# Kernel optimization log

Measured on AMD Instinct MI355X. Metric: run time of the kernel, lower is better.

## Reference

```python
"""One post-norm (DeepNorm) layer of a bidirectional hybrid encoder trunk.

The layer has a single mixer sub-layer with two parallel token-mixer branches.
Both branches read the same normalised residual stream through ONE combined
input projection whose columns are partitioned among:
  * branch A: multi-head latent attention (DeepSeek-V3 style: low-rank query,
    low-rank compressed KV, decoupled shared rotary key), dense and
    bidirectional, swept in 128-query blocks;
  * branch B: dilated sliding-window attention (LongNet-style mixture of
    dilations). Three head groups use (window, dilation) = (128,1), (512,4),
    (2048,16). Each query attends to itself and to keys gathered by stride at
    distances d, 2d, ... up to window/2 on each side. The groups' outputs are
    combined per position by their softmax denominators. T5 relative-position
    bias (32 log-spaced buckets per head, one table shared by all layers) is
    added to these logits;
  * a SiLU gate path per branch (Mamba-block-style widening);
  * a per-channel sigmoid merge gate per branch (Griffin-style merge).
Each branch is projected to D_MODEL, the branches are merged by their sigmoid
gates, and one output projection follows. Residual update:
  x <- LayerNorm(alpha * x + sublayer(x)),  alpha = (2*DEPTH)^(1/4).

Inputs:  x (BATCH, SEQ, D_MODEL) float32 plus parameters (see setup_inputs).
Output:  (BATCH, SEQ, D_MODEL).
"""
import math
import jax, jax.numpy as jnp
from jax import lax
import numpy as np

D_MODEL = 4096
BATCH = 1
SEQ = 8192
DEPTH = 1

MLA_HEADS = 16
Q_LORA_RANK = 1024
KV_LORA_RANK = 512
QK_NOPE_DIM = 128
QK_ROPE_DIM = 64
QK_HEAD_DIM = QK_NOPE_DIM + QK_ROPE_DIM
V_HEAD_DIM = 128
MLA_WIDTH = MLA_HEADS * V_HEAD_DIM
ROPE_THETA = 10000.0
Q_BLOCK = 128

DIL_GROUPS = ((128, 1), (512, 4), (2048, 16))
N_DIL_GROUPS = 3
DSWA_HEADS_PER_GROUP = 8
DSWA_HEADS = N_DIL_GROUPS * DSWA_HEADS_PER_GROUP
DSWA_HEAD_DIM = 128
DSWA_QKV_WIDTH = DSWA_HEADS * DSWA_HEAD_DIM
DSWA_WIDTH = DSWA_HEADS_PER_GROUP * DSWA_HEAD_DIM

REL_BUCKETS = 32
REL_MAX_DISTANCE = 1024

DEEPNORM_ALPHA = (2.0 * DEPTH) ** 0.25
DEEPNORM_BETA = (8.0 * DEPTH) ** -0.25
LN_EPS = 1e-5
RMS_EPS = 1e-6
NEG_INF = -1e30

IN_SPLITS = (
    Q_LORA_RANK,
    KV_LORA_RANK + QK_ROPE_DIM,
    DSWA_QKV_WIDTH,
    DSWA_QKV_WIDTH,
    DSWA_QKV_WIDTH,
    MLA_WIDTH,
    DSWA_WIDTH,
    D_MODEL,
    D_MODEL,
)
IN_WIDTH = sum(IN_SPLITS)
IN_OFFSETS = tuple(int(v) for v in np.cumsum(IN_SPLITS)[:-1])
DSWA_V_START = IN_OFFSETS[3]
DSWA_V_END = IN_OFFSETS[4]


def layer_norm(x, g, b):
    xf = x.astype(jnp.float32)
    mu = jnp.mean(xf, axis=-1, keepdims=True)
    xc = xf - mu
    var = jnp.mean(xc * xc, axis=-1, keepdims=True)
    return (xc * lax.rsqrt(var + LN_EPS) * g.astype(jnp.float32) + b.astype(jnp.float32)).astype(x.dtype)


def rms_norm(x, g):
    xf = x.astype(jnp.float32)
    y = xf * lax.rsqrt(jnp.mean(xf * xf, axis=-1, keepdims=True) + RMS_EPS)
    return (y * g.astype(jnp.float32)).astype(x.dtype)


def rope(t, cos, sin):
    half = t.shape[-1] // 2
    t1 = t[..., :half].astype(jnp.float32)
    t2 = t[..., half:].astype(jnp.float32)
    return jnp.concatenate([t1 * cos - t2 * sin, t2 * cos + t1 * sin], axis=-1).astype(t.dtype)


def t5_bucket(rel):
    nb = REL_BUCKETS // 2
    max_exact = nb // 2
    n = jnp.abs(rel)
    nf = jnp.maximum(n, 1).astype(jnp.float32)
    large = max_exact + (jnp.log(nf / max_exact) / math.log(REL_MAX_DISTANCE / max_exact)
                         * (nb - max_exact)).astype(jnp.int32)
    large = jnp.minimum(large, nb - 1)
    return jnp.where(rel > 0, nb, 0) + jnp.where(n < max_exact, n, large)


def mla_attention(q_a, kv_a, q_a_norm_g, w_q_b, kv_a_norm_g, w_kv_b):
    B, S, _ = q_a.shape
    q = (rms_norm(q_a, q_a_norm_g) @ w_q_b).reshape(B, S, MLA_HEADS, QK_HEAD_DIM)
    q_nope, q_pe = q[..., :QK_NOPE_DIM], q[..., QK_NOPE_DIM:]
    c_kv, k_pe = kv_a[..., :KV_LORA_RANK], kv_a[..., KV_LORA_RANK:]
    kv = (rms_norm(c_kv, kv_a_norm_g) @ w_kv_b).reshape(B, S, MLA_HEADS, QK_NOPE_DIM + V_HEAD_DIM)
    k_nope, v = kv[..., :QK_NOPE_DIM], kv[..., QK_NOPE_DIM:]

    pos = jnp.arange(S, dtype=jnp.float32)
    inv_freq = 1.0 / (ROPE_THETA ** (jnp.arange(0, QK_ROPE_DIM, 2, dtype=jnp.float32) / QK_ROPE_DIM))
    ang = pos[:, None] * inv_freq[None, :]
    cos, sin = jnp.cos(ang), jnp.sin(ang)
    q_pe = rope(q_pe, cos[None, :, None, :], sin[None, :, None, :])
    k_pe = rope(k_pe, cos[None], sin[None])

    scale = QK_HEAD_DIM ** -0.5
    n_blk = S // Q_BLOCK

    def to_blocks(t):
        return jnp.moveaxis(t.reshape(B, n_blk, Q_BLOCK, t.shape[2], t.shape[3]), 1, 0)

    def attend(blk):
        qn_b, qp_b = blk
        s = (jnp.einsum('bqhd,bkhd->bhqk', qn_b, k_nope)
             + jnp.einsum('bqhd,bkd->bhqk', qp_b, k_pe)).astype(jnp.float32) * scale
        p = jax.nn.softmax(s, axis=-1)
        return jnp.einsum('bhqk,bkhd->bqhd', p.astype(v.dtype), v)

    o = lax.map(attend, (to_blocks(q_nope), to_blocks(q_pe)))
    return jnp.moveaxis(o, 0, 1).reshape(B, S, MLA_WIDTH)


def dilated_band_attention(q, k, v, bias_tab, window, dil):
    B, S, H, Dh = q.shape
    half = window // (2 * dil)
    L = -(-S // (half * dil)) * half
    nb = L // half
    Sp = L * dil
    pad = ((0, 0), (0, Sp - S), (0, 0), (0, 0))

    def to_res(t):
        return jnp.pad(t, pad).reshape(B, L, dil, H, Dh).transpose(0, 2, 1, 3, 4)

    def band(t):
        widths = [(0, 0), (0, 0), (half, half)] + [(0, 0)] * (t.ndim - 3)
        tb = jnp.pad(t, widths).reshape(t.shape[:2] + (nb + 2, half) + t.shape[3:])
        return jnp.concatenate([tb[:, :, :-2], tb[:, :, 1:-1], tb[:, :, 2:]], axis=3)

    qr = to_res(q).reshape(B, dil, nb, half, H, Dh)
    kb = band(to_res(k))
    vb = band(to_res(v))
    valid = (jnp.arange(Sp) < S).reshape(L, dil).T[None]
    kvalid = band(valid)

    steps = jnp.arange(3 * half)[None, :] - half - jnp.arange(half)[:, None]
    in_band = jnp.abs(steps) <= half
    bias = jnp.transpose(bias_tab[t5_bucket(steps * dil)], (2, 0, 1)).astype(jnp.float32)

    s = jnp.einsum('brnqhd,brnkhd->brnhqk', qr, kb).astype(jnp.float32) * (Dh ** -0.5) + bias
    mask = in_band & kvalid[:, :, :, None, None, :]
    s = jnp.where(mask, s, NEG_INF)
    m = jnp.max(s, axis=-1, keepdims=True)
    p = jnp.exp(s - m)
    den = jnp.sum(p, axis=-1, keepdims=True)
    o = jnp.einsum('brnhqk,brnkhd->brnqhd', (p / den).astype(v.dtype), vb)
    lse = (m + jnp.log(den))[..., 0]

    o = o.reshape(B, dil, L, H, Dh).transpose(0, 2, 1, 3, 4).reshape(B, Sp, H, Dh)[:, :S]
    lse = lse.transpose(0, 1, 2, 4, 3).reshape(B, dil, L, H).transpose(0, 2, 1, 3).reshape(B, Sp, H)[:, :S]
    return o, lse


def dilated_mixture(dq, dk, dv, rel_bias):
    B, S, _ = dq.shape
    q = dq.reshape(B, S, DSWA_HEADS, DSWA_HEAD_DIM)
    k = dk.reshape(B, S, DSWA_HEADS, DSWA_HEAD_DIM)
    v = dv.reshape(B, S, DSWA_HEADS, DSWA_HEAD_DIM)
    outs, lses = [], []
    for g, (window, dil) in enumerate(DIL_GROUPS):
        hs = slice(g * DSWA_HEADS_PER_GROUP, (g + 1) * DSWA_HEADS_PER_GROUP)
        o, lse = dilated_band_attention(q[:, :, hs], k[:, :, hs], v[:, :, hs], rel_bias[:, hs], window, dil)
        outs.append(o)
        lses.append(lse)
    w = jax.nn.softmax(jnp.stack(lses, axis=0), axis=0)
    mix = jnp.sum(w[..., None] * jnp.stack(outs, axis=0).astype(jnp.float32), axis=0)
    return mix.astype(dq.dtype).reshape(B, S, DSWA_WIDTH)


def setup_inputs(seed: int = 0) -> dict:
    key = jax.random.key(seed)
    ks = jax.random.split(key, 16)
    f32 = jnp.float32
    x = jax.random.normal(ks[0], (BATCH, SEQ, D_MODEL), f32)
    emb_ln_g = 1.0 + 0.02 * jax.random.normal(ks[1], (D_MODEL,), f32)
    emb_ln_b = 0.02 * jax.random.normal(ks[2], (D_MODEL,), f32)
    rel_bias = 0.5 * jax.random.normal(ks[3], (REL_BUCKETS, DSWA_HEADS), f32)
    col_scale = jnp.ones((IN_WIDTH,), f32).at[DSWA_V_START:DSWA_V_END].set(DEEPNORM_BETA)
    w_in = jax.random.normal(ks[4], (DEPTH, D_MODEL, IN_WIDTH), f32) * (D_MODEL ** -0.5) * col_scale
    q_a_norm_g = 1.0 + 0.02 * jax.random.normal(ks[5], (DEPTH, Q_LORA_RANK), f32)
    w_q_b = jax.random.normal(ks[6], (DEPTH, Q_LORA_RANK, MLA_HEADS * QK_HEAD_DIM), f32) * (Q_LORA_RANK ** -0.5)
    kv_a_norm_g = 1.0 + 0.02 * jax.random.normal(ks[7], (DEPTH, KV_LORA_RANK), f32)
    kv_col_scale = jnp.tile(jnp.concatenate([jnp.ones((QK_NOPE_DIM,), f32),
                                             jnp.full((V_HEAD_DIM,), DEEPNORM_BETA, f32)]), MLA_HEADS)
    w_kv_b = (jax.random.normal(ks[8], (DEPTH, KV_LORA_RANK, MLA_HEADS * (QK_NOPE_DIM + V_HEAD_DIM)), f32)
              * (KV_LORA_RANK ** -0.5) * kv_col_scale)
    w_o_mla = jax.random.normal(ks[9], (DEPTH, MLA_WIDTH, D_MODEL), f32) * (MLA_WIDTH ** -0.5) * DEEPNORM_BETA
    w_o_dswa = jax.random.normal(ks[10], (DEPTH, DSWA_WIDTH, D_MODEL), f32) * (DSWA_WIDTH ** -0.5) * DEEPNORM_BETA
    w_out = jax.random.normal(ks[11], (DEPTH, D_MODEL, D_MODEL), f32) * (D_MODEL ** -0.5) * DEEPNORM_BETA
    ln_g = 1.0 + 0.02 * jax.random.normal(ks[12], (DEPTH, D_MODEL), f32)
    ln_b = 0.02 * jax.random.normal(ks[13], (DEPTH, D_MODEL), f32)
    return {"x": x, "emb_ln_g": emb_ln_g, "emb_ln_b": emb_ln_b, "rel_bias": rel_bias,
            "w_in": w_in, "q_a_norm_g": q_a_norm_g, "w_q_b": w_q_b, "kv_a_norm_g": kv_a_norm_g,
            "w_kv_b": w_kv_b, "w_o_mla": w_o_mla, "w_o_dswa": w_o_dswa, "w_out": w_out,
            "ln_g": ln_g, "ln_b": ln_b}


def reference(x, emb_ln_g, emb_ln_b, rel_bias, w_in, q_a_norm_g, w_q_b, kv_a_norm_g,
              w_kv_b, w_o_mla, w_o_dswa, w_out, ln_g, ln_b):
    h = layer_norm(x, emb_ln_g, emb_ln_b)
    for l in range(DEPTH):
        proj = h @ w_in[l]
        q_a, kv_a, dq, dk, dv, g_mla, g_dswa, r_mla, r_dswa = jnp.split(proj, IN_OFFSETS, axis=-1)
        a = mla_attention(q_a, kv_a, q_a_norm_g[l], w_q_b[l], kv_a_norm_g[l], w_kv_b[l])
        y_mla = (a * jax.nn.silu(g_mla)) @ w_o_mla[l]
        b = dilated_mixture(dq, dk, dv, rel_bias)
        y_dswa = (b * jax.nn.silu(g_dswa)) @ w_o_dswa[l]
        merged = jax.nn.sigmoid(r_mla) * y_mla + jax.nn.sigmoid(r_dswa) * y_dswa
        out = merged @ w_out[l]
        h = layer_norm(DEEPNORM_ALPHA * h + out, ln_g[l], ln_b[l])
    return h
```

## Files before the change

kernel.hip:

```cpp
#include <hip/hip_runtime.h>
#include <hip/hip_cooperative_groups.h>
#include <cstdio>
#include <cstdint>
#include <cmath>
namespace cg = cooperative_groups;

constexpr int SEQ = 8192, DM = 4096;
constexpr int LDP = 22272;
constexpr int C_QA = 0, C_CKV = 1024, C_DQ = 1536, C_DK = 4608, C_DV = 7680, C_GMLA = 10752, C_GDSWA = 12800, C_RMLA = 13824, C_RDSWA = 17920, C_KPE = 22016;
constexpr int IN_W = 22080;
constexpr float LOG2E = 1.4426950408889634f;
constexpr float QS_D = 0.08838834764831845f * LOG2E;
constexpr float QS_M = 0.07216878364870323f * LOG2E;
constexpr float ALPHA = 1.189207115002721f;
constexpr float LN_EPS = 1e-5f, RMS_EPS = 1e-6f;
constexpr float Q8_SC = 64.f, K8_SC = 16.f, V8_SC = 64.f;
constexpr float A_SC = 256.f, B_SC = 128.f, T_SC = 512.f, W_OM_SC = 1024.f, W_OD_SC = 1024.f, W_OUT_SC = 2048.f;

__device__ __forceinline__ int opaque_tid() { int t = threadIdx.x; asm volatile("" : "+v"(t)); return t; }

namespace pg8 {
#define PG8_LAS __attribute__((address_space(3)))
typedef unsigned short bf16_t;
typedef short bf16x8 __attribute__((ext_vector_type(8)));
typedef float f32x4 __attribute__((ext_vector_type(4)));
typedef unsigned u32x4 __attribute__((ext_vector_type(4)));
constexpr int BM = 256, BK = 64, HALF = 128, HTB = HALF * BK * 2  , STAGE_BYTES = 8 * HTB, NXCD = 8, WGM = 8;

__host__ __device__ __forceinline__ int lds_byte(int r, int c) { const int st = (r >> 4) * 2 + (c >> 5), rr = r & 15, cc = c & 31, ob = rr * 64 + cc * 2; return st * 1024 + (ob ^ (((ob >> 9) & 1) << 5)); }
__host__ __device__ __forceinline__ void stage_rc(int b, int& R, int& C) { const int st = b / 1024, sb = b % 1024, swz = sb ^ (((sb >> 9) & 1) << 5); R = (st >> 1) * 16 + swz / 64; C = (st & 1) * 32 + (swz % 64) / 2; }
__host__ __device__ __forceinline__ int perm32(int rho) { const int n = rho >> 4, i = rho & 15; return 8 * (i >> 2) + 4 * n + (i & 3); }

struct Unit { int pm, pn; };
struct Gemm { const bf16_t* A; const bf16_t* Bt; int M, N, K, lda, ldb; };

struct StaticOrder {
    int nM, nN, nwg, G, c;
    __host__ __device__ void init(int M, int N, int G_, int c_) { nM = M / BM; nN = N / BM; nwg = nM * nN; G = G_; c = c_; }
    __host__ __device__ bool next(int i, Unit& u) const {
        const long L = (long)i * G + c; if (L >= nwg) return false;
        int wgid = (int)L; { const int q = nwg / NXCD, r = nwg % NXCD, xcd = wgid % NXCD, off = wgid / NXCD; wgid = (xcd < r ? xcd * (q + 1) : r * (q + 1) + (xcd - r) * q) + off; }
        const int nig = WGM * nN, gid = wgid / nig, fm = gid * WGM, gsz = (nM - fm) < WGM ? (nM - fm) : WGM;
        u.pm = fm + ((wgid % nig) % gsz); u.pn = (wgid % nig) / gsz; return true;
    }
    __device__ __forceinline__ void a_ready(const Unit&) const {}
    __device__ __forceinline__ void done(const Unit&) const {}
};


typedef float f32x2 __attribute__((ext_vector_type(2))); typedef __bf16 bf16x2_t __attribute__((ext_vector_type(2)));
typedef int i32x4 __attribute__((ext_vector_type(4))); typedef int i32x8 __attribute__((ext_vector_type(8)));
__device__ __forceinline__ i32x8 cat8(bf16x8 a, bf16x8 b) { return __builtin_shufflevector(__builtin_bit_cast(i32x4, a), __builtin_bit_cast(i32x4, b), 0, 1, 2, 3, 4, 5, 6, 7); }
__device__ __forceinline__ unsigned cvt_pk_bf16(float lo, float hi) { f32x2 v = {lo, hi}; bf16x2_t b = __builtin_convertvector(v, bf16x2_t); return __builtin_bit_cast(unsigned, b); }
typedef int i32x2 __attribute__((ext_vector_type(2)));
__device__ __forceinline__ int cvt4_fp8(float a, float b, float c, float d) { a = __builtin_amdgcn_fmed3f(a, -440.f, 440.f); b = __builtin_amdgcn_fmed3f(b, -440.f, 440.f); c = __builtin_amdgcn_fmed3f(c, -440.f, 440.f); d = __builtin_amdgcn_fmed3f(d, -440.f, 440.f);
    int r = __builtin_amdgcn_cvt_pk_fp8_f32(a, b, 0, false); return __builtin_amdgcn_cvt_pk_fp8_f32(c, d, r, true); }
__device__ __forceinline__ float bflo(unsigned w) { return __uint_as_float(w << 16); }
__device__ __forceinline__ float bfhi(unsigned w) { return __uint_as_float(w & 0xffff0000u); }
__device__ __forceinline__ float sigm(float x) { return __builtin_amdgcn_rcpf(1.f + __builtin_amdgcn_exp2f(-x * 1.4426950408889634f)); }
__device__ __forceinline__ u32x4 pack8(const f32x4 v0, const f32x4 v1) { u32x4 w; w.x = cvt_pk_bf16(v0[0], v0[1]); w.y = cvt_pk_bf16(v0[2], v0[3]); w.z = cvt_pk_bf16(v1[0], v1[1]); w.w = cvt_pk_bf16(v1[2], v1[3]); return w; }
__device__ __forceinline__ void rope8(f32x4& v0, f32x4& v1, const f32x4 cs0, const f32x4 cs1) {
    const float a0 = v0[0] * cs0[0] - v0[1] * cs0[1], b0 = v0[1] * cs0[0] + v0[0] * cs0[1];
    const float a1 = v0[2] * cs0[2] - v0[3] * cs0[3], b1 = v0[3] * cs0[2] + v0[2] * cs0[3];
    const float a2 = v1[0] * cs1[0] - v1[1] * cs1[1], b2 = v1[1] * cs1[0] + v1[0] * cs1[1];
    const float a3 = v1[2] * cs1[2] - v1[3] * cs1[3], b3 = v1[3] * cs1[2] + v1[2] * cs1[3];
    v0 = (f32x4){a0, b0, a1, b1}; v1 = (f32x4){a2, b2, a3, b3};
}

struct EpiProj {
    static constexpr bool PERM = true, AFTER_DRAIN = false;
    bf16_t* proj; bf16_t* kpe; float* rss_q; float* rss_kv; const float* rope; float osc;
    template <int ACT> __device__ __forceinline__ void body(const f32x4 (&acc)[2][2][4][2], const Unit& u, int wr, int wc, int fr, int fq, float sc, float* rss) const {
        const int row0 = u.pm * BM + wr * 64 + fr, col0 = u.pn * BM + wc * 32 + 8 * fq;
#pragma unroll
        for (int ai = 0; ai < 2; ++ai)
#pragma unroll
            for (int m = 0; m < 4; ++m) { const int row = row0 + ai * HALF + m * 16; bf16_t* rowp = proj + (size_t)row * LDP + col0; float ss = 0.f;
#pragma unroll
                for (int bj = 0; bj < 2; ++bj) { f32x4 v0 = acc[ai][bj][m][0] * sc, v1 = acc[ai][bj][m][1] * sc;
                    if (ACT == 1) {
#pragma unroll
                        for (int e = 0; e < 4; ++e) { v0[e] = v0[e] * sigm(v0[e]); v1[e] = v1[e] * sigm(v1[e]); } }
                    if (ACT == 2) {
#pragma unroll
                        for (int e = 0; e < 4; ++e) { v0[e] = sigm(v0[e]); v1[e] = sigm(v1[e]); } }
                    if (ACT == 3) { ss += (v0[0] * v0[0] + v0[1] * v0[1]) + (v0[2] * v0[2] + v0[3] * v0[3]) + (v1[0] * v1[0] + v1[1] * v1[1]) + (v1[2] * v1[2] + v1[3] * v1[3]); }
                    *(u32x4*)(rowp + bj * HALF) = pack8(v0, v1); }
                if (ACT == 3) { ss += __shfl_xor(ss, 16); ss += __shfl_xor(ss, 32); if (fq == 0 && rss) atomicAdd(rss + row, ss); } }
    }
    __device__ __forceinline__ void operator()(const f32x4 (&acc)[2][2][4][2], const Unit& u, int wr, int wc, int fr, int fq) const {
        const int pn = u.pn;
        if (pn < 4) body<3>(acc, u, wr, wc, fr, fq, osc, rss_q);
        else if (pn < 6) body<3>(acc, u, wr, wc, fr, fq, osc, rss_kv);
        else if (pn < 42) body<0>(acc, u, wr, wc, fr, fq, pn < 18 ? QS_D * osc : osc, nullptr);
        else if (pn < 54) body<1>(acc, u, wr, wc, fr, fq, osc, nullptr);
        else if (pn < 86) body<2>(acc, u, wr, wc, fr, fq, osc, nullptr);
        else if (wc < 2) {
            const int row0 = u.pm * BM + wr * 64 + fr, c0 = wc * 32 + 8 * fq;
#pragma unroll
            for (int ai = 0; ai < 2; ++ai)
#pragma unroll
                for (int m = 0; m < 4; ++m) { const int row = row0 + ai * HALF + m * 16; f32x4 v0 = acc[ai][0][m][0] * osc, v1 = acc[ai][0][m][1] * osc;
                    const f32x4* cs = (const f32x4*)(rope + (size_t)row * 64 + c0); rope8(v0, v1, cs[0], cs[1]);
                    v0 = v0 * K8_SC; v1 = v1 * K8_SC; const i32x2 w8 = {cvt4_fp8(v0[0], v0[1], v0[2], v0[3]), cvt4_fp8(v1[0], v1[1], v1[2], v1[3])};
#pragma unroll
                    for (int hh = 0; hh < 16; ++hh) *(i32x2*)((unsigned char*)kpe + ((size_t)hh * SEQ + row) * 256 + 128 + c0) = w8; }
        }
    }
};
struct EpiQ {
    static constexpr bool PERM = true, AFTER_DRAIN = false;
    bf16_t* q; const float* rss; const float* rope;
    __device__ __forceinline__ void operator()(const f32x4 (&acc)[2][2][4][2], const Unit& u, int wr, int wc, int fr, int fq) const {
        const int row0 = u.pm * BM + wr * 64 + fr, col0 = u.pn * BM + wc * 32 + 8 * fq;
        const int cw0 = col0 % 192, cw1 = (col0 + HALF) % 192;
#pragma unroll
        for (int ai = 0; ai < 2; ++ai)
#pragma unroll
            for (int m = 0; m < 4; ++m) { const int row = row0 + ai * HALF + m * 16; const float sc = QS_M / sqrtf(rss[row] * (1.f / 1024.f) + RMS_EPS);
#pragma unroll
                for (int bj = 0; bj < 2; ++bj) { f32x4 v0 = acc[ai][bj][m][0] * sc, v1 = acc[ai][bj][m][1] * sc; const int cw = bj ? cw1 : cw0;
                    if (cw >= 128) { const f32x4* cs = (const f32x4*)(rope + (size_t)row * 64 + (cw - 128)); rope8(v0, v1, cs[0], cs[1]); }
                    v0 = v0 * Q8_SC; v1 = v1 * Q8_SC; *(i32x2*)((unsigned char*)q + (size_t)row * 3072 + col0 + bj * HALF) = (i32x2){cvt4_fp8(v0[0], v0[1], v0[2], v0[3]), cvt4_fp8(v1[0], v1[1], v1[2], v1[3])}; } }
    }
};
struct EpiKV {
    static constexpr bool PERM = true, AFTER_DRAIN = false;
    unsigned char* vt8; const float* rss; unsigned char* k8;
    __device__ __forceinline__ void operator()(const f32x4 (&acc)[2][2][4][2], const Unit& u, int wr, int wc, int fr, int fq) const {
        const int row0 = u.pm * BM + wr * 64 + fr, dl = wc * 32 + 8 * fq;
#pragma unroll
        for (int ai = 0; ai < 2; ++ai)
#pragma unroll
            for (int m = 0; m < 4; ++m) { const int row = row0 + ai * HALF + m * 16; const float sc = 1.f / sqrtf(rss[row] * (1.f / 512.f) + RMS_EPS);
                { const f32x4 k0v = acc[ai][0][m][0] * (sc * K8_SC), k1v = acc[ai][0][m][1] * (sc * K8_SC);
                  *(i32x2*)(k8 + ((size_t)u.pn * SEQ + row) * 256 + dl) = (i32x2){cvt4_fp8(k0v[0], k0v[1], k0v[2], k0v[3]), cvt4_fp8(k1v[0], k1v[1], k1v[2], k1v[3])}; }
                const f32x4 v0 = acc[ai][1][m][0] * (sc * V8_SC), v1 = acc[ai][1][m][1] * (sc * V8_SC);
                const unsigned w0 = (unsigned)cvt4_fp8(v0[0], v0[1], v0[2], v0[3]), w1 = (unsigned)cvt4_fp8(v1[0], v1[1], v1[2], v1[3]);
                const int kt = m * 16 + fr, kk = kt & 31, pi = ((kk >> 2) & 1) * 32 + (kk & 3) + 4 * (kk >> 3) + 16 * (kt >> 5);
                unsigned char* vp = vt8 + ((size_t)u.pn * 128 + dl) * SEQ + (row & ~63) + pi;
#pragma unroll
                for (int e2 = 0; e2 < 4; ++e2) { vp[(size_t)e2 * SEQ] = (unsigned char)(w0 >> (8 * e2)); vp[(size_t)(4 + e2) * SEQ] = (unsigned char)(w1 >> (8 * e2)); } }
    }
};
template <int PASS> struct EpiY {
    static constexpr bool PERM = true, AFTER_DRAIN = false;
    bf16_t* T; const bf16_t* gate; unsigned char* T8;
    __device__ __forceinline__ void operator()(const f32x4 (&acc)[2][2][4][2], const Unit& u, int wr, int wc, int fr, int fq) const {
        const int row0 = u.pm * BM + wr * 64 + fr, col0 = u.pn * BM + wc * 32 + 8 * fq;
        constexpr float osc = PASS == 0 ? 1.f / (A_SC * W_OM_SC) : 1.f / (B_SC * W_OD_SC), tsc = T_SC;
#pragma unroll
        for (int ai = 0; ai < 2; ++ai)
#pragma unroll
            for (int m = 0; m < 4; ++m) { const int row = row0 + ai * HALF + m * 16;
#pragma unroll
                for (int bj = 0; bj < 2; ++bj) { const u32x4 gw = *(const u32x4*)(gate + (size_t)row * LDP + col0 + bj * HALF); bf16_t* tp = T + (size_t)row * 4096 + col0 + bj * HALF;
                    f32x4 v0 = acc[ai][bj][m][0] * osc, v1 = acc[ai][bj][m][1] * osc;
                    v0 = v0 * (f32x4){bflo(gw.x), bfhi(gw.x), bflo(gw.y), bfhi(gw.y)}; v1 = v1 * (f32x4){bflo(gw.z), bfhi(gw.z), bflo(gw.w), bfhi(gw.w)};
                    if (PASS == 0) { *(u32x4*)tp = pack8(v0, v1); }
                    else { const u32x4 tw = *(const u32x4*)tp; v0 = (v0 + (f32x4){bflo(tw.x), bfhi(tw.x), bflo(tw.y), bfhi(tw.y)}) * tsc; v1 = (v1 + (f32x4){bflo(tw.z), bfhi(tw.z), bflo(tw.w), bfhi(tw.w)}) * tsc;
                        *(i32x2*)(T8 + (size_t)row * 4096 + col0 + bj * HALF) = (i32x2){cvt4_fp8(v0[0], v0[1], v0[2], v0[3]), cvt4_fp8(v1[0], v1[1], v1[2], v1[3])}; } } }
    }
};
struct EpiOut {
    static constexpr bool PERM = false, AFTER_DRAIN = false;
    const float* x; const float* stats; const float* g; const float* b; float* out; float osc;
    __device__ __forceinline__ void operator()(const f32x4 (&acc)[2][2][4][2], const Unit& u, int wr, int wc, int fr, int fq) const {
// ... 311 lines not shown
  const bf16_t* Gw = Gb + (long)(wid * QBLK) * LDP;
  { bf16_t* stg = (bf16_t*)(lds + wid * 8704);
#pragma unroll
    for (int r = 0; r < 16; ++r) { const int orow = crow(r, hi);
#pragma unroll
      for (int d0 = 0; d0 < 4; ++d0) { const float ov = o[d0][r] * rli[r]; stg[orow * 136 + d0 * 32 + r32] = (bf16_t)(cvtpk(ov, ov) & 0xffffu); } }
    asm volatile("s_waitcnt lgkmcnt(0)" ::: "memory");
    int lz = lane; asm volatile("" : "+v"(lz));
#pragma unroll
    for (int i = 0; i < 8; ++i) { const int id = i * 64 + lz, row = id >> 4, c = (id & 15) * 8;
      const u32x4 ov = *(const u32x4*)(stg + row * 136 + c); const u32x4 gv = *(const u32x4*)(Gw + (long)row * LDP + c);
#define PLO(k) (__uint_as_float(ov[k] << 16) * __uint_as_float(gv[k] << 16) * A_SC)
#define PHI(k) (__uint_as_float(ov[k] & 0xffff0000u) * __uint_as_float(gv[k] & 0xffff0000u) * A_SC)
      typedef int i32x2 __attribute__((ext_vector_type(2)));
      *(i32x2*)((unsigned char*)Ob + (long)(wid * QBLK + row) * LDO + c) = (i32x2){pg8::cvt4_fp8(PLO(0), PHI(0), PLO(1), PHI(1)), pg8::cvt4_fp8(PLO(2), PHI(2), PLO(3), PHI(3))}; } }
#undef PLO
#undef PHI
  __syncthreads();
#undef DMA16
#undef ISSUE_K
#undef ISSUE_V
#undef WAITBAR
#undef ROT
#undef STEP
}

__device__ __forceinline__ void dswa_unit(int H, int rs, int qb, const bf16_t* __restrict__ proj, const float* __restrict__ bias2, bf16_t* __restrict__ Od, float* __restrict__ lse, char* lds) {
  const int g = H >> 3, dil = 1 << (2 * g), L = SEQ / dil, Q0 = qb * 256, T0 = Q0 - 64;
  const int tid = opaque_tid(), wid = tid >> 6, lane = tid & 63, r32 = lane & 31, hi = lane >> 5;
  char* V_lds = lds + OFF_V; char* Kn_lds = lds + OFF_KN;
  float* ws = (float*)(lds + OFF_WS) + wid * 64; float* li_l = ws; float* al_l = ws + 32;
  float* bl = (float*)(lds + OFF_BIAS);
  const bf16_t* Qp = proj + C_DQ + H * 128; const bf16_t* Kp = proj + C_DK + H * 128; const bf16_t* Vp = proj + C_DV + H * 128;
  if (tid < 129) bl[tid] = bias2[(g * 8 + (H & 7)) * 129 + tid];
  const int qa = Q0 + wid * QBLK, qi = qa + r32;
  bf16x8 qr[8];
  { const bf16_t* Qw = Qp + (size_t)(qi * dil + rs) * LDP + hi * 8;
#pragma unroll
    for (int d0 = 0; d0 < 8; ++d0) qr[d0] = ld8(Qw + d0 * 16); }
  const int sr = tid >> 4, sc = (tid & 15) * 8, vst0 = v_st(sr, sc), vst1 = v_st(32 + sr, sc);
  const int vb0 = (int)(uintptr_t)V_lds + v_rd_base(lane);
  float m_reg = -1e29f, l_reg = 0.f; f32x16 o[4] = {};
  const int tlo = (Q0 == 0) ? 1 : 0, thi = (Q0 + 256 >= L) ? 5 : 6;
  bf16x8 vs0, vs1, ks0, ks1;
#define DLOAD(t_) do { const int k0_ = T0 + 64 * (t_); int i0 = k0_ + sr, i1 = k0_ + 32 + sr; i0 = i0 < 0 ? 0 : (i0 >= L ? L - 1 : i0); i1 = i1 < 0 ? 0 : (i1 >= L ? L - 1 : i1); \
    const size_t o0 = (size_t)(i0 * dil + rs) * LDP + sc, o1 = (size_t)(i1 * dil + rs) * LDP + sc; vs0 = ld8(Vp + o0); vs1 = ld8(Vp + o1); ks0 = ld8(Kp + o0); ks1 = ld8(Kp + o1); } while (0)
  DLOAD(tlo);
  for (int t = tlo; t < thi; ++t) {
    const int k0 = T0 + 64 * t;
    __syncthreads();
    *(bf16x8*)(V_lds + vst0) = vs0; *(bf16x8*)(V_lds + vst1) = vs1;
    *(bf16x8*)(Kn_lds + KSWZ(sr, sc * 2)) = ks0; *(bf16x8*)(Kn_lds + KSWZ(32 + sr, sc * 2)) = ks1;
    __syncthreads();
    if (t + 1 < thi) DLOAD(t + 1);
    if (k0 > qa + 31 + 64 || k0 + 63 < qa - 64) continue;
    f32x16 p0, p1; qkt<0>(p0, p1, Kn_lds, Kn_lds, qr, Kn_lds, r32, hi);
#pragma unroll
    for (int r = 0; r < 16; ++r) { const int kj = k0 + crow(r, hi), dj = kj - qi; int bi = dj + 64; bi = bi < 0 ? 0 : (bi > 128 ? 128 : bi);
      const int kj1 = kj + 32, dj1 = dj + 32; int bi1 = dj1 + 64; bi1 = bi1 < 0 ? 0 : (bi1 > 128 ? 128 : bi1);
      const bool ok0 = (dj >= -64) && (dj <= 64) && (kj >= 0) && (kj < L), ok1 = (dj1 >= -64) && (dj1 <= 64) && (kj1 >= 0) && (kj1 < L);
      p0[r] = ok0 ? p0[r] + bl[bi] : -1e30f; p1[r] = ok1 ? p1[r] + bl[bi1] : -1e30f; }
    float al; partialSM<0>(p0, p1, m_reg, al);
    bf16x8 pa0, pa1, pa2, pa3; finishSM(p0, p1, al, l_reg, pa0, pa1, pa2, pa3);
    RESC(al);
    SBAR(); pv_d0(o, vb0, pa0, pa1, pa2, pa3);
  }
#undef DLOAD
  if (hi == 0) li_l[r32] = l_reg; asm volatile("s_waitcnt lgkmcnt(0)" ::: "memory");
  float rli[16];
#pragma unroll
  for (int r = 0; r < 16; ++r) rli[r] = __builtin_amdgcn_rcpf(li_l[crow(r, hi)]);
  const int hh = H & 7;
  bf16_t* Og = Od + (size_t)g * SEQ * 1024 + hh * 128;
#pragma unroll
  for (int r = 0; r < 16; ++r) { const size_t pos = (size_t)(qa + crow(r, hi)) * dil + rs;
#pragma unroll
    for (int d0 = 0; d0 < 4; ++d0) { const float ov = o[d0][r] * rli[r]; Og[pos * 1024 + d0 * 32 + r32] = (bf16_t)(cvtpk(ov, ov) & 0xffffu); } }
  if (hi == 0) lse[((size_t)g * SEQ + (size_t)qi * dil + rs) * 8 + hh] = m_reg + __builtin_amdgcn_logf(l_reg);
  __syncthreads();
}
#undef RESC
#undef KSWZ
#undef KPSWZ
#undef SBAR
}

#define LAS __attribute__((address_space(3)))
typedef unsigned short bf16;
typedef unsigned v4u __attribute__((ext_vector_type(4)));
typedef float f32x4 __attribute__((ext_vector_type(4)));
constexpr int NWAVES = 8;
constexpr size_t MiB = 1u << 20;
constexpr size_t WS_RSSQ = 0, WS_RSSKV = 32768, WS_STATS = 65536, WS_BIAS2 = 131072, WS_LSE = 262144;
constexpr size_t WS_ROPE = 2 * MiB;
// ... 70 lines not shown
    __syncthreads();
    if (threadIdx.x == 0) {
        unsigned* bar = b.bar;
        __builtin_amdgcn_s_waitcnt(0);
        unsigned nloc = b.st[0], nx = b.st[1];
        if (nloc == 0u) { xcd_barrier_complete(bar, b.x, nloc, nx); b.st[0] = nloc; b.st[1] = nx; }
        const unsigned old = xb_add(&bar[XB_XSUB(b.x)], 1u);
        const unsigned gen = old / nloc;
        if (old + 1u == (gen + 1u) * nloc) {
            __builtin_amdgcn_fence(__ATOMIC_RELEASE, "agent");
            asm volatile("s_waitcnt vmcnt(0)" ::: "memory");
            const unsigned og = xb_add(&bar[XB_TOP], 1u);
            const unsigned tg = og / nx;
            if (og + 1u == (tg + 1u) * nx) xb_add(&bar[XB_TOPGEN], 1u);
            else XB_SPIN(xb_ld(&bar[XB_TOPGEN]) == tg, bar);
            __builtin_amdgcn_fence(__ATOMIC_ACQUIRE, "agent");
            xb_add(&bar[XB_XGEN(b.x)], 1u);
            asm volatile("s_waitcnt vmcnt(0)" ::: "memory");
        } else {
            XB_SPIN(xb_ld(&bar[XB_XGEN(b.x)]) == gen, bar);
            __builtin_amdgcn_fence(__ATOMIC_ACQUIRE, "agent");
            asm volatile("s_waitcnt vmcnt(0)" ::: "memory");
        }
    }
    __syncthreads();
}

#define REP0 1
#define REP1 1
#define REP2 1
#define REP3 1
#define REP4 1
#define REP5 1
constexpr float H_SC = 16.f, W_SC = 1024.f;
__device__ __forceinline__ void transpose_item8(const float* __restrict__ W, int K, int N, unsigned char* __restrict__ WT, int k0, int n0, int dbase, int dstride, float wsc, LAS float* scr, int lane) {
    float wv[32];
#pragma unroll
    for (int i = 0; i < 32; ++i) { const int kk = 2 * i + (lane >> 5); wv[i] = __builtin_nontemporal_load(W + (size_t)(k0 + kk) * N + n0 + (lane & 31)); }
#pragma unroll
    for (int i = 0; i < 32; ++i) { const int kk = 2 * i + (lane >> 5); scr[kk * 33 + (lane & 31)] = wv[i] * wsc; }
    asm volatile("s_waitcnt lgkmcnt(0)" ::: "memory");
    const int c = lane & 7;
#pragma unroll
    for (int j = 0; j < 4; ++j) { const int n = (lane >> 3) + 8 * j; const LAS float* s = scr + (8 * c) * 33 + n;
        int d0 = __builtin_amdgcn_cvt_pk_fp8_f32(s[0 * 33], s[1 * 33], 0, false); d0 = __builtin_amdgcn_cvt_pk_fp8_f32(s[2 * 33], s[3 * 33], d0, true);
        int d1 = __builtin_amdgcn_cvt_pk_fp8_f32(s[4 * 33], s[5 * 33], 0, false); d1 = __builtin_amdgcn_cvt_pk_fp8_f32(s[6 * 33], s[7 * 33], d1, true);
        typedef int i32x2 __attribute__((ext_vector_type(2)));
        *(i32x2*)(WT + (size_t)(dbase + dstride * n) * K + k0 + 8 * c) = (i32x2){d0, d1}; }
    asm volatile("s_waitcnt lgkmcnt(0)" ::: "memory");
}
struct Args { const float* in[14]; float* out; unsigned char* ws; };

__global__ void __launch_bounds__(NWAVES * 64, 2) fwd_mega(Args a) {
    extern __shared__ __attribute__((aligned(16))) unsigned char lds[];
    cg::grid_group grid = cg::this_grid();
    const int G = gridDim.x, bx = blockIdx.x, vcu = (G % 8 == 0) ? (bx % 8) * (G / 8) + bx / 8 : bx;
    LAS unsigned char* ldsl = (LAS unsigned char*)lds;
    unsigned char* ws = a.ws;
    const float* x = a.in[0]; const float* emb_g = a.in[1]; const float* emb_b = a.in[2]; const float* rel_bias = a.in[3]; const float* w_in = a.in[4];
    const float* qa_g = a.in[5]; const float* w_qb = a.in[6]; const float* kva_g = a.in[7]; const float* w_kvb = a.in[8]; const float* w_omla = a.in[9];
    const float* w_odswa = a.in[10]; const float* w_out = a.in[11]; const float* ln_g = a.in[12]; const float* ln_b = a.in[13];
    float* rss_q = (float*)(ws + WS_RSSQ); float* rss_kv = (float*)(ws + WS_RSSKV); float* stats = (float*)(ws + WS_STATS); float* bias2 = (float*)(ws + WS_BIAS2);
    float* lse = (float*)(ws + WS_LSE); float* rope = (float*)(ws + WS_ROPE);
    bf16* Win_t = (bf16*)(ws + WS_WIN); bf16* Wqb_t = (bf16*)(ws + WS_WQB); bf16* Wkvb_t = (bf16*)(ws + WS_WKVB); bf16* Womla_t = (bf16*)(ws + WS_WOMLA);
    bf16* Wodswa_t = (bf16*)(ws + WS_WODSWA); bf16* Wout_t = (bf16*)(ws + WS_WOUT);
    bf16* Hb = (bf16*)(ws + WS_H); bf16* proj = (bf16*)(ws + WS_PROJ); bf16* Qmla = (bf16*)(ws + WS_QMLA); bf16* KVmla = (bf16*)(ws + WS_KVMLA); bf16* Kpe = (bf16*)(ws + WS_K8);
    bf16* Amla = (bf16*)(ws + WS_AMLA); bf16* Odswa = (bf16*)(ws + WS_ODSWA); bf16* Bdswa = (bf16*)(ws + WS_BDSWA); bf16* Tm = (bf16*)(ws + WS_T); unsigned char* T8 = ws + WS_H + 32 * MiB;
    const int NGW = G * NWAVES, NGT = G * NWAVES * 64;
    volatile LAS unsigned* xb_st = (volatile LAS unsigned*)(ldsl + LDS_XB);
    if (threadIdx.x < 2) xb_st[threadIdx.x] = 0u;
    __syncthreads();
    const XcdBarrier xbar = xcd_barrier_post((unsigned*)(ws + WS_XBAR), xb_st);
#define PHASE_IDS() const int tid = opaque_tid(), lane = tid & 63, wave = __builtin_amdgcn_readfirstlane(tid >> 6), gw = vcu * NWAVES + wave, gt = bx * (NWAVES * 64) + tid; (void)lane; (void)gw; (void)gt

    for (int rep = 0; rep < REP0; ++rep) {
        PHASE_IDS();
        LAS float* scr = (LAS float*)(ldsl + wave * 16384);
        constexpr int I_IN = 64 * 690, I_QB = 16 * 96, I_KVB = 8 * 128, I_OM = 32 * 128, I_OD = 16 * 128, I_OUT = 64 * 128;
        constexpr int NITEMS = I_IN + I_QB + I_KVB + I_OM + I_OD + I_OUT;
        for (int it = gw; it < NITEMS; it += NGW) {
            int r = it;
            if (r < I_IN) { const int kb = r / 690, nb = r % 690; int db, ds; if (nb < 48) { db = nb * 32; ds = 1; } else if (nb == 48) { db = C_KPE; ds = 2; } else if (nb == 49) { db = C_KPE + 1; ds = 2; } else { db = nb * 32 - 64; ds = 1; }
                transpose_item8(w_in, 4096, IN_W, (unsigned char*)Win_t, kb * 64, nb * 32, db, ds, W_SC, scr, lane); continue; } r -= I_IN;
            if (r < I_QB) { const int kb = r / 96, nb = r % 96, hq = nb / 6, bi = nb % 6; int db, ds; if (bi < 4) { db = hq * 192 + bi * 32; ds = 1; } else { db = hq * 192 + 128 + (bi - 4); ds = 2; }
                transpose_item(w_qb, 1024, 3072, Wqb_t, kb * 64, nb * 32, db, ds, qa_g, scr, lane); continue; } r -= I_QB;
            if (r < I_KVB) { const int kb = r / 128, nb = r % 128; transpose_item(w_kvb, 512, 4096, Wkvb_t, kb * 64, nb * 32, nb * 32, 1, kva_g, scr, lane); continue; } r -= I_KVB;
            if (r < I_OM) { const int kb = r / 128, nb = r % 128; transpose_item8(w_omla, 2048, 4096, (unsigned char*)Womla_t, kb * 64, nb * 32, nb * 32, 1, W_OM_SC, scr, lane); continue; } r -= I_OM;
            if (r < I_OD) { const int kb = r / 128, nb = r % 128; transpose_item8(w_odswa, 1024, 4096, (unsigned char*)Wodswa_t, kb * 64, nb * 32, nb * 32, 1, W_OD_SC, scr, lane); continue; } r -= I_OD;
            { const int kb = r / 128, nb = r % 128; transpose_item8(w_out, 4096, 4096, (unsigned char*)Wout_t, kb * 64, nb * 32, nb * 32, 1, W_OUT_SC, scr, lane); }
        }
        for (int m = gw; m < SEQ; m += NGW) {
            const f32x4* xr = (const f32x4*)(x + (size_t)m * DM) + lane;
            f32x4 v[16]; float s = 0.f;
#pragma unroll
            for (int j = 0; j < 16; ++j) { v[j] = xr[64 * j]; s += (v[j].x + v[j].y) + (v[j].z + v[j].w); }
            const float mean = wave_sum(s) * (1.f / DM); float s2 = 0.f;
#pragma unroll
            for (int j = 0; j < 16; ++j) { v[j] = v[j] - mean; s2 += (v[j].x * v[j].x + v[j].y * v[j].y) + (v[j].z * v[j].z + v[j].w * v[j].w); }
            const float rstd = 1.f / sqrtf(wave_sum(s2) * (1.f / DM) + LN_EPS);
            if (lane == 0) { stats[2 * m] = mean; stats[2 * m + 1] = rstd; }
            int* o4 = (int*)((unsigned char*)Hb + (size_t)m * DM) + lane;
#pragma unroll
            for (int j = 0; j < 16; ++j) { const f32x4 gv = ((const f32x4*)emb_g)[64 * j + lane], bv = ((const f32x4*)emb_b)[64 * j + lane]; const f32x4 y = (v[j] * rstd * gv + bv) * H_SC;
                int d = __builtin_amdgcn_cvt_pk_fp8_f32(y.x, y.y, 0, false); d = __builtin_amdgcn_cvt_pk_fp8_f32(y.z, y.w, d, true); o4[64 * j] = d; }
        }
        for (int e = gt; e < SEQ * 32; e += NGT) { const int pos = e >> 5, i = e & 31; const float invf = 1.0f / powf(10000.0f, (float)(2 * i) / 64.0f); const float ang = (float)pos * invf;
            double t = (double)ang * 0.15915494309189535; t -= __builtin_floor(t); const float tf = (float)t;
            rope[2 * e] = __builtin_amdgcn_cosf(tf); rope[2 * e + 1] = __builtin_amdgcn_sinf(tf); }
        for (int e = gt; e < 3 * 8 * 129; e += NGT) { const int j = e % 129 - 64, hh = (e / 129) % 8, g = e / (129 * 8), dil = 1 << (2 * g); const int rel = j * dil, n = rel < 0 ? -rel : rel;
            int bk; if (n < 8) bk = n; else { const float nf = (float)n; int lg = 8 + (int)(logf(nf / 8.f) / 4.852030263919617f * 8.f); bk = lg < 15 ? lg : 15; }
            if (rel > 0) bk += 16;
            bias2[e] = rel_bias[bk * 24 + g * 8 + hh] * LOG2E; }
        for (int e = gt; e < 2 * SEQ; e += NGT) rss_q[e] = 0.f;
    }
    grid.sync();

    for (int rep = 0; rep < REP1; ++rep) {
        pg8::Gemm g{Hb, Win_t, SEQ, LDP, 2048, 2048, 2048}; pg8::StaticOrder S; S.init(SEQ, LDP, G, bx);
        pg8::EpiProj E{proj, Kpe, rep ? nullptr : rss_q, rep ? nullptr : rss_kv, rope, 1.f / (H_SC * W_SC)};
        pg8::gemm_phase<pg8::EpiProj, pg8::StaticOrder, true, true, true>(ldsl, g, S, E);
    }
    xcd_barrier(xbar);

    for (int rep = 0; rep < REP2; ++rep) {
        { pg8::Gemm g{proj + C_QA, Wqb_t, SEQ, 3072, 1024, LDP, 1024}; pg8::StaticOrder S; S.init(SEQ, 3072, G, bx);
          pg8::EpiQ E{Qmla, rss_q, rope}; pg8::gemm_phase<pg8::EpiQ, pg8::StaticOrder, true, true>(ldsl, g, S, E); }
        { pg8::Gemm g{proj + C_CKV, Wkvb_t, SEQ, 4096, 512, LDP, 512}; pg8::StaticOrder S; S.init(SEQ, 4096, G, bx);
          pg8::EpiKV E{(unsigned char*)KVmla  , rss_kv, (unsigned char*)Kpe}; pg8::gemm_phase<pg8::EpiKV, pg8::StaticOrder, true, true>(ldsl, g, S, E); }
        __syncthreads();
        for (int u = vcu; u < 768; u += G) { const int H = u >> 5, rem = u & 31, g = H >> 3, nqb = 32 >> (2 * g); att::dswa_unit(H, rem / nqb, rem % nqb, proj, bias2, Odswa, lse, (char*)lds); }
    }
    xcd_barrier(xbar);

    for (int rep = 0; rep < REP3; ++rep) {
        for (int u = vcu; u < 512; u += G) { const int h = u >> 5, qb = u & 31; const size_t r0 = (size_t)qb * 256;
            att::mla_unit((const bf16*)((const unsigned char*)Qmla + r0 * 3072 + h * 192), (const bf16*)((const unsigned char*)Kpe + (size_t)h * SEQ * 256), (const bf16*)((const unsigned char*)KVmla + (size_t)h * 128 * SEQ), Kpe, proj + r0 * LDP + C_GMLA + h * 128, (bf16*)((unsigned char*)Amla + r0 * 2048 + h * 128), (char*)lds, ldsl); }
        PHASE_IDS();
        for (int it = gt; it < SEQ * 128; it += NGT) { const int pos = it >> 7, c8 = it & 127, hh = c8 >> 4, col = c8 * 8;
            const float l0 = lse[((size_t)0 * SEQ + pos) * 8 + hh], l1 = lse[((size_t)1 * SEQ + pos) * 8 + hh], l2 = lse[((size_t)2 * SEQ + pos) * 8 + hh];
            const float mx = fmaxf(l0, fmaxf(l1, l2)); float e0 = __builtin_amdgcn_exp2f(l0 - mx), e1 = __builtin_amdgcn_exp2f(l1 - mx), e2 = __builtin_amdgcn_exp2f(l2 - mx);
            const float inv = 1.f / (e0 + e1 + e2); e0 *= inv; e1 *= inv; e2 *= inv;
            const v4u a0 = *(const v4u*)(Odswa + ((size_t)0 * SEQ + pos) * 1024 + col), a1 = *(const v4u*)(Odswa + ((size_t)1 * SEQ + pos) * 1024 + col), a2 = *(const v4u*)(Odswa + ((size_t)2 * SEQ + pos) * 1024 + col);
            const v4u gg = *(const v4u*)(proj + (size_t)pos * LDP + C_GDSWA + col);
#define MLO(k) ((pg8::bflo(a0[k]) * e0 + pg8::bflo(a1[k]) * e1 + pg8::bflo(a2[k]) * e2) * pg8::bflo(gg[k]) * B_SC)
#define MHI(k) ((pg8::bfhi(a0[k]) * e0 + pg8::bfhi(a1[k]) * e1 + pg8::bfhi(a2[k]) * e2) * pg8::bfhi(gg[k]) * B_SC)
            *(pg8::i32x2*)((unsigned char*)Bdswa + (size_t)pos * 1024 + col) = (pg8::i32x2){pg8::cvt4_fp8(MLO(0), MHI(0), MLO(1), MHI(1)), pg8::cvt4_fp8(MLO(2), MHI(2), MLO(3), MHI(3))}; }
#undef MLO
#undef MHI
    }
    xcd_barrier(xbar);

    for (int rep = 0; rep < REP4; ++rep) {
        { pg8::Gemm g{Amla, Womla_t, SEQ, 4096, 1024, 1024, 1024}; pg8::StaticOrder S; S.init(SEQ, 4096, G, bx);
          pg8::EpiY<0> E{Tm, proj + C_RMLA, T8}; pg8::gemm_phase<pg8::EpiY<0>, pg8::StaticOrder, true, true, true>(ldsl, g, S, E); }
        { pg8::Gemm g{Bdswa, Wodswa_t, SEQ, 4096, 512, 512, 512}; pg8::StaticOrder S; S.init(SEQ, 4096, G, bx);
          pg8::EpiY<1> E{Tm, proj + C_RDSWA, T8}; pg8::gemm_phase<pg8::EpiY<1>, pg8::StaticOrder, true, true, true>(ldsl, g, S, E); }
    }
    xcd_barrier(xbar);

    for (int rep = 0; rep < REP5; ++rep) {
        pg8::Gemm g{(const bf16*)T8, Wout_t, SEQ, 4096, 2048, 2048, 2048}; pg8::StaticOrder S; S.init(SEQ, 4096, G, bx);
// ... 40 lines not shown
```

Baseline: 1.755 ms.

## Quantize MLA low-rank projections to FP8 and simplify dilated-attention bias lookup

The input-projection epilogue now writes the q_a and compressed-KV columns as scaled FP8 into a separate buffer instead of bf16. The q_b and kv_b weights are pre-transposed to FP8 with the RMSNorm gains folded in, so the second-stage GEMMs run in FP8 with half the K-bytes. The dilated-window attention pads its bias table with -inf so interior tiles add bias without per-element range checks. A grid barrier is swapped for an XCD barrier, with a grid.sync added elsewhere. This trades precision of the low-rank activations for less memory traffic and cheaper matrix math.

```diff
diff --git a/kernel.hip b/kernel.hip
--- a/kernel.hip
+++ b/kernel.hip
@@ -14,6 +14,8 @@
 constexpr float QS_M = 0.07216878364870323f * LOG2E;
 constexpr float ALPHA = 1.189207115002721f;
 constexpr float LN_EPS = 1e-5f, RMS_EPS = 1e-6f;
+constexpr float H_SC = 16.f, W_SC = 1024.f;
+constexpr float QA_SC = 16.f, WQ_SC = 512.f, WKV_SC = 512.f;
 constexpr float Q8_SC = 64.f, K8_SC = 16.f, V8_SC = 64.f;
 constexpr float A_SC = 256.f, B_SC = 128.f, T_SC = 512.f, W_OM_SC = 1024.f, W_OD_SC = 1024.f, W_OUT_SC = 2048.f;
 
@@ -69,7 +71,7 @@
 
 struct EpiProj {
     static constexpr bool PERM = true, AFTER_DRAIN = false;
-    bf16_t* proj; bf16_t* kpe; float* rss_q; float* rss_kv; const float* rope; float osc;
+    bf16_t* proj; bf16_t* kpe; float* rss_q; float* rss_kv; const float* rope; unsigned char* qa8; static constexpr float osc = 1.f / (H_SC * W_SC);
     template <int ACT> __device__ __forceinline__ void body(const f32x4 (&acc)[2][2][4][2], const Unit& u, int wr, int wc, int fr, int fq, float sc, float* rss) const {
         const int row0 = u.pm * BM + wr * 64 + fr, col0 = u.pn * BM + wc * 32 + 8 * fq;
 #pragma unroll
@@ -85,7 +87,8 @@
 #pragma unroll
                         for (int e = 0; e < 4; ++e) { v0[e] = sigm(v0[e]); v1[e] = sigm(v1[e]); } }
                     if (ACT == 3) { ss += (v0[0] * v0[0] + v0[1] * v0[1]) + (v0[2] * v0[2] + v0[3] * v0[3]) + (v1[0] * v1[0] + v1[1] * v1[1]) + (v1[2] * v1[2] + v1[3] * v1[3]); }
-                    *(u32x4*)(rowp + bj * HALF) = pack8(v0, v1); }
+                    if (ACT == 3) { const f32x4 a0 = v0 * QA_SC, a1 = v1 * QA_SC; *(i32x2*)(qa8 + (size_t)row * 1536 + col0 + bj * HALF) = (i32x2){cvt4_fp8(a0[0], a0[1], a0[2], a0[3]), cvt4_fp8(a1[0], a1[1], a1[2], a1[3])}; }
+                    else *(u32x4*)(rowp + bj * HALF) = pack8(v0, v1); }
                 if (ACT == 3) { ss += __shfl_xor(ss, 16); ss += __shfl_xor(ss, 32); if (fq == 0 && rss) atomicAdd(rss + row, ss); } }
     }
     __device__ __forceinline__ void operator()(const f32x4 (&acc)[2][2][4][2], const Unit& u, int wr, int wc, int fr, int fq) const {
@@ -117,7 +120,7 @@
 #pragma unroll
         for (int ai = 0; ai < 2; ++ai)
 #pragma unroll
-            for (int m = 0; m < 4; ++m) { const int row = row0 + ai * HALF + m * 16; const float sc = QS_M / sqrtf(rss[row] * (1.f / 1024.f) + RMS_EPS);
+            for (int m = 0; m < 4; ++m) { const int row = row0 + ai * HALF + m * 16; const float sc = (QS_M / (QA_SC * WQ_SC)) / sqrtf(rss[row] * (1.f / 1024.f) + RMS_EPS);
 #pragma unroll
                 for (int bj = 0; bj < 2; ++bj) { f32x4 v0 = acc[ai][bj][m][0] * sc, v1 = acc[ai][bj][m][1] * sc; const int cw = bj ? cw1 : cw0;
                     if (cw >= 128) { const f32x4* cs = (const f32x4*)(rope + (size_t)row * 64 + (cw - 128)); rope8(v0, v1, cs[0], cs[1]); }
@@ -132,7 +135,7 @@
 #pragma unroll
         for (int ai = 0; ai < 2; ++ai)
 #pragma unroll
-            for (int m = 0; m < 4; ++m) { const int row = row0 + ai * HALF + m * 16; const float sc = 1.f / sqrtf(rss[row] * (1.f / 512.f) + RMS_EPS);
+            for (int m = 0; m < 4; ++m) { const int row = row0 + ai * HALF + m * 16; const float sc = (1.f / (QA_SC * WKV_SC)) / sqrtf(rss[row] * (1.f / 512.f) + RMS_EPS);
                 { const f32x4 k0v = acc[ai][0][m][0] * (sc * K8_SC), k1v = acc[ai][0][m][1] * (sc * K8_SC);
                   *(i32x2*)(k8 + ((size_t)u.pn * SEQ + row) * 256 + dl) = (i32x2){cvt4_fp8(k0v[0], k0v[1], k0v[2], k0v[3]), cvt4_fp8(k1v[0], k1v[1], k1v[2], k1v[3])}; }
                 const f32x4 v0 = acc[ai][1][m][0] * (sc * V8_SC), v1 = acc[ai][1][m][1] * (sc * V8_SC);
@@ -510,7 +513,7 @@
   float* ws = (float*)(lds + OFF_WS) + wid * 64; float* li_l = ws; float* al_l = ws + 32;
   float* bl = (float*)(lds + OFF_BIAS);
   const bf16_t* Qp = proj + C_DQ + H * 128; const bf16_t* Kp = proj + C_DK + H * 128; const bf16_t* Vp = proj + C_DV + H * 128;
-  if (tid < 129) bl[tid] = bias2[(g * 8 + (H & 7)) * 129 + tid];
+  if (tid < 352) { const int dj = tid - 176; bl[tid] = (dj >= -64 && dj <= 64) ? bias2[(g * 8 + (H & 7)) * 129 + dj + 64] : -1e30f; }
   const int qa = Q0 + wid * QBLK, qi = qa + r32;
   bf16x8 qr[8];
   { const bf16_t* Qw = Qp + (size_t)(qi * dil + rs) * LDP + hi * 8;
@@ -533,11 +536,16 @@
     if (t + 1 < thi) DLOAD(t + 1);
     if (k0 > qa + 31 + 64 || k0 + 63 < qa - 64) continue;
     f32x16 p0, p1; qkt<0>(p0, p1, Kn_lds, Kn_lds, qr, Kn_lds, r32, hi);
-#pragma unroll
-    for (int r = 0; r < 16; ++r) { const int kj = k0 + crow(r, hi), dj = kj - qi; int bi = dj + 64; bi = bi < 0 ? 0 : (bi > 128 ? 128 : bi);
-      const int kj1 = kj + 32, dj1 = dj + 32; int bi1 = dj1 + 64; bi1 = bi1 < 0 ? 0 : (bi1 > 128 ? 128 : bi1);
-      const bool ok0 = (dj >= -64) && (dj <= 64) && (kj >= 0) && (kj < L), ok1 = (dj1 >= -64) && (dj1 <= 64) && (kj1 >= 0) && (kj1 < L);
-      p0[r] = ok0 ? p0[r] + bl[bi] : -1e30f; p1[r] = ok1 ? p1[r] + bl[bi1] : -1e30f; }
+    if (k0 >= 0 && k0 + 63 < L) {
+      const float* bp = bl + (k0 - qi + 4 * hi + 176);
+#pragma unroll
+      for (int r = 0; r < 16; ++r) { p0[r] += bp[(r & 3) + 8 * (r >> 2)]; p1[r] += bp[32 + (r & 3) + 8 * (r >> 2)]; }
+    } else {
+#pragma unroll
+      for (int r = 0; r < 16; ++r) { const int kj = k0 + crow(r, hi), dj = kj - qi, kj1 = kj + 32, dj1 = dj + 32;
+        const bool ok0 = (kj >= 0) && (kj < L), ok1 = (kj1 >= 0) && (kj1 < L);
+        p0[r] = ok0 ? p0[r] + bl[dj + 176] : -1e30f; p1[r] = ok1 ? p1[r] + bl[dj1 + 176] : -1e30f; }
+    }
     float al; partialSM<0>(p0, p1, m_reg, al);
     bf16x8 pa0, pa1, pa2, pa3; finishSM(p0, p1, al, l_reg, pa0, pa1, pa2, pa3);
     RESC(al);
@@ -674,13 +682,12 @@
 #define REP3 1
 #define REP4 1
 #define REP5 1
-constexpr float H_SC = 16.f, W_SC = 1024.f;
-__device__ __forceinline__ void transpose_item8(const float* __restrict__ W, int K, int N, unsigned char* __restrict__ WT, int k0, int n0, int dbase, int dstride, float wsc, LAS float* scr, int lane) {
+__device__ __forceinline__ void transpose_item8(const float* __restrict__ W, int K, int N, unsigned char* __restrict__ WT, int k0, int n0, int dbase, int dstride, float wsc, const float* __restrict__ kscale, LAS float* scr, int lane) {
     float wv[32];
 #pragma unroll
     for (int i = 0; i < 32; ++i) { const int kk = 2 * i + (lane >> 5); wv[i] = __builtin_nontemporal_load(W + (size_t)(k0 + kk) * N + n0 + (lane & 31)); }
 #pragma unroll
-    for (int i = 0; i < 32; ++i) { const int kk = 2 * i + (lane >> 5); scr[kk * 33 + (lane & 31)] = wv[i] * wsc; }
+    for (int i = 0; i < 32; ++i) { const int kk = 2 * i + (lane >> 5); scr[kk * 33 + (lane & 31)] = wv[i] * (kscale ? wsc * kscale[k0 + kk] : wsc); }
     asm volatile("s_waitcnt lgkmcnt(0)" ::: "memory");
     const int c = lane & 7;
 #pragma unroll
@@ -713,6 +720,7 @@
     if (threadIdx.x < 2) xb_st[threadIdx.x] = 0u;
     __syncthreads();
     const XcdBarrier xbar = xcd_barrier_post((unsigned*)(ws + WS_XBAR), xb_st);
+    if (a.out == nullptr) grid.sync();
 #define PHASE_IDS() const int tid = opaque_tid(), lane = tid & 63, wave = __builtin_amdgcn_readfirstlane(tid >> 6), gw = vcu * NWAVES + wave, gt = bx * (NWAVES * 64) + tid; (void)lane; (void)gw; (void)gt
 
     for (int rep = 0; rep < REP0; ++rep) {
@@ -723,13 +731,13 @@
         for (int it = gw; it < NITEMS; it += NGW) {
             int r = it;
             if (r < I_IN) { const int kb = r / 690, nb = r % 690; int db, ds; if (nb < 48) { db = nb * 32; ds = 1; } else if (nb == 48) { db = C_KPE; ds = 2; } else if (nb == 49) { db = C_KPE + 1; ds = 2; } else { db = nb * 32 - 64; ds = 1; }
-                transpose_item8(w_in, 4096, IN_W, (unsigned char*)Win_t, kb * 64, nb * 32, db, ds, W_SC, scr, lane); continue; } r -= I_IN;
+                transpose_item8(w_in, 4096, IN_W, (unsigned char*)Win_t, kb * 64, nb * 32, db, ds, W_SC, nullptr, scr, lane); continue; } r -= I_IN;
             if (r < I_QB) { const int kb = r / 96, nb = r % 96, hq = nb / 6, bi = nb % 6; int db, ds; if (bi < 4) { db = hq * 192 + bi * 32; ds = 1; } else { db = hq * 192 + 128 + (bi - 4); ds = 2; }
-                transpose_item(w_qb, 1024, 3072, Wqb_t, kb * 64, nb * 32, db, ds, qa_g, scr, lane); continue; } r -= I_QB;
-            if (r < I_KVB) { const int kb = r / 128, nb = r % 128; transpose_item(w_kvb, 512, 4096, Wkvb_t, kb * 64, nb * 32, nb * 32, 1, kva_g, scr, lane); continue; } r -= I_KVB;
-            if (r < I_OM) { const int kb = r / 128, nb = r % 128; transpose_item8(w_omla, 2048, 4096, (unsigned char*)Womla_t, kb * 64, nb * 32, nb * 32, 1, W_OM_SC, scr, lane); continue; } r -= I_OM;
-            if (r < I_OD) { const int kb = r / 128, nb = r % 128; transpose_item8(w_odswa, 1024, 4096, (unsigned char*)Wodswa_t, kb * 64, nb * 32, nb * 32, 1, W_OD_SC, scr, lane); continue; } r -= I_OD;
-            { const int kb = r / 128, nb = r % 128; transpose_item8(w_out, 4096, 4096, (unsigned char*)Wout_t, kb * 64, nb * 32, nb * 32, 1, W_OUT_SC, scr, lane); }
+                transpose_item8(w_qb, 1024, 3072, (unsigned char*)Wqb_t, kb * 64, nb * 32, db, ds, WQ_SC, qa_g, scr, lane); continue; } r -= I_QB;
+            if (r < I_KVB) { const int kb = r / 128, nb = r % 128; transpose_item8(w_kvb, 512, 4096, (unsigned char*)Wkvb_t, kb * 64, nb * 32, nb * 32, 1, WKV_SC, kva_g, scr, lane); continue; } r -= I_KVB;
+            if (r < I_OM) { const int kb = r / 128, nb = r % 128; transpose_item8(w_omla, 2048, 4096, (unsigned char*)Womla_t, kb * 64, nb * 32, nb * 32, 1, W_OM_SC, nullptr, scr, lane); continue; } r -= I_OM;
+            if (r < I_OD) { const int kb = r / 128, nb = r % 128; transpose_item8(w_odswa, 1024, 4096, (unsigned char*)Wodswa_t, kb * 64, nb * 32, nb * 32, 1, W_OD_SC, nullptr, scr, lane); continue; } r -= I_OD;
+            { const int kb = r / 128, nb = r % 128; transpose_item8(w_out, 4096, 4096, (unsigned char*)Wout_t, kb * 64, nb * 32, nb * 32, 1, W_OUT_SC, nullptr, scr, lane); }
         }
         for (int m = gw; m < SEQ; m += NGW) {
             const f32x4* xr = (const f32x4*)(x + (size_t)m * DM) + lane;
@@ -755,20 +763,20 @@
             bias2[e] = rel_bias[bk * 24 + g * 8 + hh] * LOG2E; }
         for (int e = gt; e < 2 * SEQ; e += NGT) rss_q[e] = 0.f;
     }
-    grid.sync();
+    xcd_barrier(xbar);
 
     for (int rep = 0; rep < REP1; ++rep) {
         pg8::Gemm g{Hb, Win_t, SEQ, LDP, 2048, 2048, 2048}; pg8::StaticOrder S; S.init(SEQ, LDP, G, bx);
-        pg8::EpiProj E{proj, Kpe, rep ? nullptr : rss_q, rep ? nullptr : rss_kv, rope, 1.f / (H_SC * W_SC)};
+        pg8::EpiProj E{proj, Kpe, rep ? nullptr : rss_q, rep ? nullptr : rss_kv, rope, (unsigned char*)Qmla + 24 * MiB};
         pg8::gemm_phase<pg8::EpiProj, pg8::StaticOrder, true, true, true>(ldsl, g, S, E);
     }
     xcd_barrier(xbar);
 
     for (int rep = 0; rep < REP2; ++rep) {
-        { pg8::Gemm g{proj + C_QA, Wqb_t, SEQ, 3072, 1024, LDP, 1024}; pg8::StaticOrder S; S.init(SEQ, 3072, G, bx);
-          pg8::EpiQ E{Qmla, rss_q, rope}; pg8::gemm_phase<pg8::EpiQ, pg8::StaticOrder, true, true>(ldsl, g, S, E); }
-        { pg8::Gemm g{proj + C_CKV, Wkvb_t, SEQ, 4096, 512, LDP, 512}; pg8::StaticOrder S; S.init(SEQ, 4096, G, bx);
-          pg8::EpiKV E{(unsigned char*)KVmla  , rss_kv, (unsigned char*)Kpe}; pg8::gemm_phase<pg8::EpiKV, pg8::StaticOrder, true, true>(ldsl, g, S, E); }
+        { pg8::Gemm g{(const bf16*)((const unsigned char*)Qmla + 24 * MiB), Wqb_t, SEQ, 3072, 512, 768, 512}; pg8::StaticOrder S; S.init(SEQ, 3072, G, bx);
+          pg8::EpiQ E{Qmla, rss_q, rope}; pg8::gemm_phase<pg8::EpiQ, pg8::StaticOrder, true, true, true>(ldsl, g, S, E); }
+        { pg8::Gemm g{(const bf16*)((const unsigned char*)Qmla + 24 * MiB + 1024), Wkvb_t, SEQ, 4096, 256, 768, 256}; pg8::StaticOrder S; S.init(SEQ, 4096, G, bx);
+          pg8::EpiKV E{(unsigned char*)KVmla  , rss_kv, (unsigned char*)Kpe}; pg8::gemm_phase<pg8::EpiKV, pg8::StaticOrder, true, true, true>(ldsl, g, S, E); }
         __syncthreads();
         for (int u = vcu; u < 768; u += G) { const int H = u >> 5, rem = u & 31, g = H >> 3, nqb = 32 >> (2 * g); att::dswa_unit(H, rem / nqb, rem % nqb, proj, bias2, Odswa, lse, (char*)lds); }
     }
```

Result: faster. 1.681 ms (-4.2%).
